# Kernel optimization log

Hardware: AMD Instinct MI355X
Metric: run time of the kernel (lower is better)

Reference implementation:

```python
"""One layer of a bidirectional hybrid encoder trunk (macaron + parallel gated token mixers).

Inputs:
  x          (BATCH, SEQ, D_MODEL) float32 residual stream
  positions  (BATCH, SEQ) int32 absolute token positions (rotary phase)
  parameters stacked with a leading DEPTH axis (final_norm is (D_MODEL,)).
Output:
  (BATCH, SEQ, D_MODEL) float32

Per layer:
  h = h + 1/2 * SwiGLU(RMSNorm(h))                          # macaron half-step FFN (pre)
  n = RMSNorm(h); z = n @ W_in                               # one combined input projection
     z -> [c_q | c_kv | k_rope | u_ssm | gate_attn | gate_ssm]
  attn = MLA(c_q, c_kv, k_rope)  (bidirectional, rotary on decoupled dims)
  ssm  = GLU(GELU(S5_fwd(u) + S5_bwd(u) + D*u))               # bidirectional complex-diagonal SSM
  h = h + (sig(gate_attn)*attn@W_oa + sig(gate_ssm)*ssm@W_os) @ W_out
  h = h + 1/2 * SwiGLU(RMSNorm(h))                          # macaron half-step FFN (post)
out = RMSNorm(h)
"""
import math
import jax, jax.numpy as jnp
from jax import lax

D_MODEL = 1024
BATCH = 8
SEQ = 8192
DEPTH = 1

MLA_HEADS = 8
Q_LORA_RANK = 256
KV_LORA_RANK = 128
QK_NOPE_DIM = 64
QK_ROPE_DIM = 32
V_HEAD_DIM = 64
ROPE_THETA = 10000.0
Q_BLOCK = 128
SSM_GROUP = 16
SSM_GROUPS = 32
SSM_WIDTH = SSM_GROUP * SSM_GROUPS
SSM_STATE = 64
DT_MIN = 0.001
DT_MAX = 0.1
D_FF = 2816
FFN_RES = 0.5
EPS = 1e-6
MAX_POS_OFFSET = 4096

OFF_CQ = 0
OFF_CKV = OFF_CQ + Q_LORA_RANK
OFF_KR = OFF_CKV + KV_LORA_RANK
OFF_U = OFF_KR + QK_ROPE_DIM
OFF_GA = OFF_U + SSM_WIDTH
OFF_GS = OFF_GA + D_MODEL
IN_PROJ = OFF_GS + D_MODEL


def _rmsnorm(x, g):
    x32 = x.astype(jnp.float32)
    y = x32 * lax.rsqrt(jnp.mean(x32 * x32, axis=-1, keepdims=True) + EPS)
    return (y * g.astype(jnp.float32)).astype(x.dtype)


def _swiglu(x, w_gate, w_up, w_down):
    return (jax.nn.silu(x @ w_gate) * (x @ w_up)) @ w_down


def _rope_tables(positions):
    inv_freq = ROPE_THETA ** (-jnp.arange(0, QK_ROPE_DIM, 2, dtype=jnp.float32) / QK_ROPE_DIM)
    ang = positions.astype(jnp.float32)[..., None] * inv_freq
    return jnp.cos(ang), jnp.sin(ang)


def _apply_rope(t, cos, sin):
    half = t.shape[-1] // 2
    cos = cos.astype(t.dtype)
    sin = sin.astype(t.dtype)
    t1, t2 = t[..., :half], t[..., half:]
    return jnp.concatenate([t1 * cos - t2 * sin, t2 * cos + t1 * sin], axis=-1)


def _mla_attention(q_nope, q_rope, k_nope, k_rope, v):
    """Bidirectional MLA attention swept over 128-query blocks.
    q_nope (B,S,H,dn), q_rope (B,S,H,dr), k_nope (B,S,H,dn), k_rope (B,S,dr) shared, v (B,S,H,dv)."""
    b, s, h, _ = q_nope.shape
    dv = v.shape[-1]
    n_blk = s // Q_BLOCK
    scale = (QK_NOPE_DIM + QK_ROPE_DIM) ** -0.5

    def blocks(t):
        return t.reshape((b, n_blk, Q_BLOCK) + t.shape[2:]).swapaxes(0, 1)

    def attend(qs):
        qn, qr = qs
        sc = (jnp.einsum('bqhd,bkhd->bhqk', qn, k_nope)
              + jnp.einsum('bqhr,bkr->bhqk', qr, k_rope))
        p = jax.nn.softmax(sc.astype(jnp.float32) * scale, axis=-1).astype(v.dtype)
        return jnp.einsum('bhqk,bkhd->bqhd', p, v)

    o = lax.map(attend, (blocks(q_nope), blocks(q_rope)))
    return o.swapaxes(0, 1).reshape(b, s, h * dv)


def _ssm_direction(u, lam_re, lam_im, log_dt, b_re, b_im, c_re, c_im, reverse):
    """One direction of the grouped S5 layer, float32.
    u (S,B,G,I) real; lam (G,P); log_dt (G,); b (G,P,I); c (G,I,P). Returns Re(C h) (S,B,G,I)."""
    dt = jnp.exp(log_dt)[:, None]
    mag = jnp.exp(lam_re * dt)
    lb_re = mag * jnp.cos(lam_im * dt)
    lb_im = mag * jnp.sin(lam_im * dt)
    den = lam_re * lam_re + lam_im * lam_im
    nr = lb_re - 1.0
    k_re = (nr * lam_re + lb_im * lam_im) / den
    k_im = (lb_im * lam_re - nr * lam_im) / den
    bb_re = k_re[..., None] * b_re - k_im[..., None] * b_im
    bb_im = k_re[..., None] * b_im + k_im[..., None] * b_re
    x_re = jnp.einsum('sbgi,gpi->sbgp', u, bb_re)
    x_im = jnp.einsum('sbgi,gpi->sbgp', u, bb_im)
    seq = u.shape[0]
    a_re = jnp.broadcast_to(lb_re, (seq, 1) + lb_re.shape)
    a_im = jnp.broadcast_to(lb_im, (seq, 1) + lb_im.shape)

    def combine(e1, e2):
        ar1, ai1, xr1, xi1 = e1
        ar2, ai2, xr2, xi2 = e2
        ar = ar2 * ar1 - ai2 * ai1
        ai = ar2 * ai1 + ai2 * ar1
        xr = ar2 * xr1 - ai2 * xi1 + xr2
        xi = ar2 * xi1 + ai2 * xr1 + xi2
        return (ar, ai, xr, xi)

    _, _, h_re, h_im = lax.associative_scan(combine, (a_re, a_im, x_re, x_im),
                                            reverse=reverse, axis=0)
    return (jnp.einsum('sbgp,gip->sbgi', h_re, c_re)
            - jnp.einsum('sbgp,gip->sbgi', h_im, c_im))


def setup_inputs(seed: int = 0) -> dict:
    key = jax.random.key(seed)
    ks = iter(jax.random.split(key, 48))
    f32 = jnp.float32

    def nrm(shape, fan_in):
        return jax.random.normal(next(ks), shape, f32) * (fan_in ** -0.5)

    def gain(shape):
        return 1.0 + 0.02 * jax.random.normal(next(ks), shape, f32)

    L, D, G, P, I = DEPTH, D_MODEL, SSM_GROUPS, SSM_STATE, SSM_GROUP
    x = jax.random.normal(next(ks), (BATCH, SEQ, D), f32)
    offset = jax.random.randint(next(ks), (BATCH, 1), 0, MAX_POS_OFFSET, dtype=jnp.int32)
    positions = (jnp.arange(SEQ, dtype=jnp.int32)[None, :] + offset).astype(jnp.int32)

    n_idx = jnp.arange(P, dtype=f32)
    lam_re = -0.5 + 0.01 * jax.random.normal(next(ks), (L, 2, G, P), f32)
    lam_im = jnp.pi * n_idx + 0.01 * jax.random.normal(next(ks), (L, 2, G, P), f32)
    log_dt = jax.random.uniform(next(ks), (L, 2, G), f32,
                                minval=math.log(DT_MIN), maxval=math.log(DT_MAX))

    return {
        "x": x,
        "positions": positions,
        "ffn1_norm": gain((L, D)),
        "ffn1_w_gate": nrm((L, D, D_FF), D),
        "ffn1_w_up": nrm((L, D, D_FF), D),
        "ffn1_w_down": nrm((L, D_FF, D), D_FF),
        "mix_norm": gain((L, D)),
        "w_in": nrm((L, D, IN_PROJ), D),
        "q_norm": gain((L, Q_LORA_RANK)),
        "w_uq": nrm((L, Q_LORA_RANK, MLA_HEADS * (QK_NOPE_DIM + QK_ROPE_DIM)), Q_LORA_RANK),
        "kv_norm": gain((L, KV_LORA_RANK)),
        "w_ukv": nrm((L, KV_LORA_RANK, MLA_HEADS * (QK_NOPE_DIM + V_HEAD_DIM)), KV_LORA_RANK),
        "w_o_attn": nrm((L, MLA_HEADS * V_HEAD_DIM, D), MLA_HEADS * V_HEAD_DIM),
        "ssm_lambda_re": lam_re,
        "ssm_lambda_im": lam_im,
        "ssm_log_dt": log_dt,
        "ssm_b_re": nrm((L, 2, G, P, I), 2 * I),
        "ssm_b_im": nrm((L, 2, G, P, I), 2 * I),
        "ssm_c_re": nrm((L, 2, G, I, P), 2 * P),
        "ssm_c_im": nrm((L, 2, G, I, P), 2 * P),
        "ssm_d": jax.random.normal(next(ks), (L, SSM_WIDTH), f32),
        "w_glu": nrm((L, SSM_WIDTH, 2 * SSM_WIDTH), SSM_WIDTH),
        "b_glu": 0.01 * jax.random.normal(next(ks), (L, 2 * SSM_WIDTH), f32),
        "w_o_ssm": nrm((L, SSM_WIDTH, D), SSM_WIDTH),
        "w_out": nrm((L, D, D), D),
        "ffn2_norm": gain((L, D)),
        "ffn2_w_gate": nrm((L, D, D_FF), D),
        "ffn2_w_up": nrm((L, D, D_FF), D),
        "ffn2_w_down": nrm((L, D_FF, D), D_FF),
        "final_norm": gain((D,)),
    }


def reference(x, positions, ffn1_norm, ffn1_w_gate, ffn1_w_up, ffn1_w_down, mix_norm, w_in,
              q_norm, w_uq, kv_norm, w_ukv, w_o_attn, ssm_lambda_re, ssm_lambda_im,
              ssm_log_dt, ssm_b_re, ssm_b_im, ssm_c_re, ssm_c_im, ssm_d, w_glu, b_glu,
              w_o_ssm, w_out, ffn2_norm, ffn2_w_gate, ffn2_w_up, ffn2_w_down, final_norm):
    b, s, _ = x.shape
    f32 = jnp.float32
    cos, sin = _rope_tables(positions)
    h = x
    for l in range(DEPTH):
        h = h + FFN_RES * _swiglu(_rmsnorm(h, ffn1_norm[l]), ffn1_w_gate[l], ffn1_w_up[l], ffn1_w_down[l])

        n = _rmsnorm(h, mix_norm[l])
        z = n @ w_in[l]
        c_q = z[..., OFF_CQ:OFF_CKV]
        c_kv = z[..., OFF_CKV:OFF_KR]
        k_r = z[..., OFF_KR:OFF_U]
        u = z[..., OFF_U:OFF_GA]
        g_attn = z[..., OFF_GA:OFF_GS]
        g_ssm = z[..., OFF_GS:IN_PROJ]

        q = (_rmsnorm(c_q, q_norm[l]) @ w_uq[l]).reshape(b, s, MLA_HEADS, QK_NOPE_DIM + QK_ROPE_DIM)
        q_nope = q[..., :QK_NOPE_DIM]
        q_rope = _apply_rope(q[..., QK_NOPE_DIM:], cos[:, :, None, :], sin[:, :, None, :])
        kv = (_rmsnorm(c_kv, kv_norm[l]) @ w_ukv[l]).reshape(b, s, MLA_HEADS, QK_NOPE_DIM + V_HEAD_DIM)
        k_nope = kv[..., :QK_NOPE_DIM]
        v = kv[..., QK_NOPE_DIM:]
        k_rope = _apply_rope(k_r, cos, sin)
        attn = _mla_attention(q_nope, q_rope, k_nope, k_rope, v)

        u32 = u.astype(f32)
        ug = u32.reshape(b, s, SSM_GROUPS, SSM_GROUP).swapaxes(0, 1)
        y_dirs = []
        for direction, rev in ((0, False), (1, True)):
            y_dirs.append(_ssm_direction(
                ug,
                ssm_lambda_re[l, direction].astype(f32), ssm_lambda_im[l, direction].astype(f32),
                ssm_log_dt[l, direction].astype(f32),
                ssm_b_re[l, direction].astype(f32), ssm_b_im[l, direction].astype(f32),
                ssm_c_re[l, direction].astype(f32), ssm_c_im[l, direction].astype(f32),
                rev))
        y_ssm = (y_dirs[0] + y_dirs[1]).swapaxes(0, 1).reshape(b, s, SSM_WIDTH)
        y_ssm = (y_ssm + ssm_d[l].astype(f32) * u32).astype(x.dtype)
        glu = jax.nn.gelu(y_ssm) @ w_glu[l] + b_glu[l]
        ssm_out = glu[..., :SSM_WIDTH] * jax.nn.sigmoid(glu[..., SSM_WIDTH:])

        merged = (jax.nn.sigmoid(g_attn) * (attn @ w_o_attn[l])
                  + jax.nn.sigmoid(g_ssm) * (ssm_out @ w_o_ssm[l]))
        h = h + merged @ w_out[l]

        h = h + FFN_RES * _swiglu(_rmsnorm(h, ffn2_norm[l]), ffn2_w_gate[l], ffn2_w_up[l], ffn2_w_down[l])
    return _rmsnorm(h, final_norm)
```

## Files before the change

### kernel.hip

```cpp
#include <hip/hip_runtime.h>
#include <hip/hip_cooperative_groups.h>
#include <cstdio>
#include <cstdint>
namespace cg = cooperative_groups;

#define LAS __attribute__((address_space(3)))
#define DI __device__ __forceinline__
typedef unsigned short bf16_t;
typedef short bf16x8 __attribute__((ext_vector_type(8)));
typedef short s16x4 __attribute__((ext_vector_type(4)));
typedef float f32x2 __attribute__((ext_vector_type(2)));
typedef float f32x4 __attribute__((ext_vector_type(4)));
typedef float f32x16 __attribute__((ext_vector_type(16)));
typedef unsigned u32x2 __attribute__((ext_vector_type(2)));
typedef unsigned u32x4 __attribute__((ext_vector_type(4)));
typedef __bf16 bf16x2_t __attribute__((ext_vector_type(2)));

constexpr int NB = 8, SEQ = 8192, T = NB * SEQ, D = 1024, FF = 2816, NH = 8;
constexpr int NIN = 3072;
constexpr int CL = 32, NCH = SEQ / CL;
constexpr int MG = T / CL;
constexpr int KP = 768;
constexpr float EPS = 1e-6f;
constexpr float QSCALE = 0.14724438f;
// ... 375 lines not shown
    }
};

struct Args { const void* in[30]; float* out; unsigned char* ws; };
typedef __attribute__((address_space(4))) const char* kseg_t;
DI const void* karg(int idx) { kseg_t kp = (kseg_t)__builtin_amdgcn_kernarg_segment_ptr(); asm volatile("" : "+s"(kp)); return *(const void* const __attribute__((address_space(4)))*)(kp + idx * 8); }
#define INF(i) ((const float*)karg(i))
#define KOUT ((float*)karg(30))
#define KWS ((unsigned char*)karg(31))
enum { I_X = 0, I_POS, I_N1, I_WG1, I_WU1, I_WD1, I_NMIX, I_WIN, I_QN, I_WUQ, I_KVN, I_WUKV, I_WOA, I_LRE, I_LIM, I_LDT, I_BRE, I_BIM, I_CRE, I_CIM, I_DSK, I_WGLU, I_BGLU, I_WOS, I_WOUT, I_N2, I_WG2, I_WU2, I_WD2, I_NF };

template <class F> DI void prep_item(const F& f, int K, int nblk, bf16_t* WT, LAS float* scr, int item, int lane) {
    const int kb = item / nblk, nb = item % nblk, k0 = 64 * kb, n0 = 32 * nb;
#pragma unroll 8
    for (int i = 0; i < 32; ++i) { const int kk = 2 * i + (lane >> 5); scr[kk * 33 + (lane & 31)] = f(k0 + kk, n0 + (lane & 31)); }
    asm volatile("s_waitcnt lgkmcnt(0)" ::: "memory");
    const int c = lane & 7;
#pragma unroll
    for (int j = 0; j < 4; ++j) { const int n = (lane >> 3) + 8 * j; const LAS float* s = scr + (8 * c) * 33 + n;
        u32x4 o; o.x = pk2(s[0 * 33], s[1 * 33]); o.y = pk2(s[2 * 33], s[3 * 33]); o.z = pk2(s[4 * 33], s[5 * 33]); o.w = pk2(s[6 * 33], s[7 * 33]);
        *(u32x4*)(WT + (size_t)(n0 + n) * K + k0 + 8 * c) = o; }
    asm volatile("s_waitcnt lgkmcnt(0)" ::: "memory");
}
struct FGateUp { const float *wg, *wu, *gain; DI float operator()(int k, int n) const { const int col = (n >> 8) * 128 + (n & 127); const long delta = (n & 128) ? ((const char*)wu - (const char*)wg) : 0l; const float* w = (const float*)((const char*)wg + delta); return w[(size_t)k * FF + col] * gain[k]; } };
struct FPlain { const float* w; int N; DI float operator()(int k, int n) const { return w[(size_t)k * N + n]; } };
struct FWin { const float *w, *gain; DI float operator()(int k, int n) const {
    int src;
    if (n < 384) src = n; else if (n < 416) { const int j = n - 384; src = 384 + (j & 1) * 16 + (j >> 1); } else if (n < 512) src = -1; else src = n - 96;
    return src < 0 ? 0.f : w[(size_t)k * 2976 + src] * gain[k]; } };
struct FWuq { const float *w, *gain; DI float operator()(int k, int n) const { const int h = n / 96, d = n % 96; int src = n; if (d >= 64) { const int j = d - 64; src = h * 96 + 64 + (j & 1) * 16 + (j >> 1); } return w[(size_t)k * 768 + src] * gain[k]; } };
struct FWukv { const float *w, *gain; int off; DI float operator()(int k, int n) const { return w[(size_t)k * 1024 + (n >> 6) * 128 + off + (n & 63)] * gain[k]; } };
struct FWglu { const float* w; DI float operator()(int k, int n) const { return w[(size_t)k * 1024 + ((n >> 7) & 1) * 512 + (n >> 8) * 128 + (n & 127)]; } };

DI void lam_pow(float lre, float lim, float dt, float e, float& pr, float& pi) { const float mag = expf(e * lre * dt), ang = e * (lim * dt); pr = mag * cosf(ang); pi = mag * sinf(ang); }
DI void lam_kfac(float lre, float lim, float dt, float& kr, float& ki) { float br, bi; lam_pow(lre, lim, dt, 1.0f, br, bi); const float den = lre * lre + lim * lim, nr = br - 1.0f; kr = (nr * lre + bi * lim) / den; ki = (bi * lre - nr * lim) / den; }

constexpr int KS_STRIDE = 208, VS_STRIDE = 144, KS_BYTES = 64 * KS_STRIDE, VS_BYTES = 64 * VS_STRIDE, VOFF = 2 * KS_BYTES, NKT = SEQ / 64;
#define ATT_STEP(KTX, LKN, LKR, LVT, WKN, WKR, WVT, sc0, sc1, sn0, sn1) do { const int kt_ = (KTX); \
            if ((kt_) + 3 < NKT) { const size_t k3 = (size_t)((kt_) + 3) * 64; LKN = *(const u32x4*)(gkn + k3 * 512); if (tid < 256) LKR = *(const u32x4*)(gkr + k3 * 32); } \
            if ((kt_) + 2 < NKT) LVT = *(const u32x4*)(gvt + (size_t)((kt_) + 2) * 64); \
            bf16x8 kf[12]; \
            { const LAS unsigned char* kp = lds + ((kt_ + 1) & 1) * KS_BYTES + r * KS_STRIDE + hh * 16; \
            _Pragma("unroll") \
              for (int s = 0; s < 6; ++s) { kf[2 * s] = *(const LAS bf16x8*)(kp + s * 32); kf[2 * s + 1] = *(const LAS bf16x8*)(kp + 32 * KS_STRIDE + s * 32); } } \
            __builtin_amdgcn_sched_barrier(0); \
            float mx = max3f(sc0[0], sc0[1], sc0[2]); \
            _Pragma("unroll") \
            for (int i = 3; i < 15; i += 2) mx = max3f(mx, sc0[i], sc0[i + 1]); \
            mx = max3f(mx, sc0[15], sc1[0]); \
            _Pragma("unroll") \
            for (int i = 1; i < 15; i += 2) mx = max3f(mx, sc1[i], sc1[i + 1]); \
            mx = fmaxf(mx, sc1[15]); \
            mx = fmaxf(mx, __shfl_xor(mx, 32)); \
            const bool up = (kt_ == 0) | (mx > 6.0f); \
            if (__builtin_amdgcn_ballot_w64(up) != 0ull) { \
                const float delta = up ? mx : 0.f, alpha = __builtin_amdgcn_exp2f(-delta); \
                lrun *= alpha; \
            _Pragma("unroll") \
                for (int i = 0; i < 16; ++i) { negm[i] -= delta; sc0[i] -= delta; sc1[i] -= delta; o0[i] *= alpha; o1[i] *= alpha; } \
            } \
            sn0 = negm; sn1 = negm; \
            const LAS unsigned char* vp = lds + VOFF + (kt_ & 1) * VS_BYTES + r * VS_STRIDE + hh * 16; \
            u32x4 vf[8]; \
            _Pragma("unroll") \
            for (int s2 = 0; s2 < 4; ++s2) { vf[2 * s2] = *(const LAS u32x4*)(vp + 32 * s2); vf[2 * s2 + 1] = *(const LAS u32x4*)(vp + 32 * VS_STRIDE + 32 * s2); } \
            _Pragma("unroll") \
            for (int s = 0; s < 6; ++s) { \
                sn0 = __builtin_amdgcn_mfma_f32_32x32x16_bf16(kf[2 * s], qf[s], sn0, 0, 0, 0); \
                sn1 = __builtin_amdgcn_mfma_f32_32x32x16_bf16(kf[2 * s + 1], qf[s], sn1, 0, 0, 0); } \
            \
            float ps = 0.f; \
            _Pragma("unroll") \
            for (int i = 0; i < 16; ++i) { sc0[i] = __builtin_amdgcn_exp2f(sc0[i]); sc1[i] = __builtin_amdgcn_exp2f(sc1[i]); ps += sc0[i] + sc1[i]; } \
            lrun += ps; \
            _Pragma("unroll") \
            for (int s2 = 0; s2 < 4; ++s2) { \
                u32x4 pw; \
                if (s2 < 2) { const int e = 8 * (s2 & 1); pw.x = pk2(sc0[e], sc0[e + 1]); pw.y = pk2(sc0[e + 2], sc0[e + 3]); pw.z = pk2(sc0[e + 4], sc0[e + 5]); pw.w = pk2(sc0[e + 6], sc0[e + 7]); } \
                else { const int e = 8 * (s2 & 1); pw.x = pk2(sc1[e], sc1[e + 1]); pw.y = pk2(sc1[e + 2], sc1[e + 3]); pw.z = pk2(sc1[e + 4], sc1[e + 5]); pw.w = pk2(sc1[e + 6], sc1[e + 7]); } \
                const bf16x8 pf = __builtin_bit_cast(bf16x8, pw); \
                o0 = __builtin_amdgcn_mfma_f32_32x32x16_bf16(__builtin_bit_cast(bf16x8, vf[2 * s2]), pf, o0, 0, 0, 0); \
                o1 = __builtin_amdgcn_mfma_f32_32x32x16_bf16(__builtin_bit_cast(bf16x8, vf[2 * s2 + 1]), pf, o1, 0, 0, 0); } \
            if ((kt_) + 2 < NKT) { *(LAS u32x4*)(lds + ((kt_) & 1) * KS_BYTES + lkn) = WKN; if (tid < 256) *(LAS u32x4*)(lds + ((kt_) & 1) * KS_BYTES + lkr) = WKR; } \
            if ((kt_) + 1 < NKT) { *(LAS u32x2*)(lds + (((kt_) + 1) & 1) * VS_BYTES + lvt) = (u32x2){WVT.x, WVT.y}; *(LAS u32x2*)(lds + (((kt_) + 1) & 1) * VS_BYTES + lvt + 16) = (u32x2){WVT.z, WVT.w}; } \
            __syncthreads(); \
            } while (0)
DI void attn_phase(LAS unsigned char* lds, const int wid, const bf16_t* Q, const bf16_t* Kn, const bf16_t* Kr, const bf16_t* Vt, bf16_t* O, int G, int c) {
    const int lane = lane_id(), tid = wid * 64 + lane, r = lane & 31, hh = lane >> 5;
    for (int it = 0;; ++it) {
        const long L = (long)it * G + c; if (L >= 2048) break;
        const int xcd = (int)(L & 7), idx = (int)(L >> 3), bh = (idx >> 5) * 8 + xcd, qb = idx & 31, b = bh >> 3, h = bh & 7;
        const size_t tok0 = (size_t)b * SEQ;
        const int q0 = qb * 256 + wid * 32;
        bf16x8 qf[6];
        { const bf16_t* qp = Q + (tok0 + q0 + r) * 768 + h * 96 + 8 * hh;
#pragma unroll
          for (int s = 0; s < 6; ++s) qf[s] = *(const bf16x8*)(qp + 16 * s); }
        f32x16 o0, o1, negm;
#pragma unroll
        for (int i = 0; i < 16; ++i) { o0[i] = 0.f; o1[i] = 0.f; negm[i] = 0.f; }
        float lrun = 0.f;
        const int skey = tid >> 3, sch = tid & 7;
        const int rkey = (tid & 255) >> 2, rch = tid & 3;
        const bf16_t* gkn = Kn + (tok0 + skey) * 512 + h * 64 + sch * 8;
        const bf16_t* gkr = Kr + (tok0 + rkey) * 32 + rch * 8;
        const bf16_t* gvt = Vt + (size_t)(h * 64 + skey) * T + tok0 + sch * 8;
        const unsigned lkn = skey * KS_STRIDE + sch * 16, lkr = rkey * KS_STRIDE + 128 + rch * 16, lvt = VOFF + skey * VS_STRIDE + (sch >> 1) * 32 + (sch & 1) * 8;
        u32x4 rkn = *(const u32x4*)gkn, rvt = *(const u32x4*)gvt, rkr = {0u, 0u, 0u, 0u};
        if (tid < 256) rkr = *(const u32x4*)gkr;
        *(LAS u32x4*)(lds + lkn) = rkn; *(LAS u32x2*)(lds + lvt) = (u32x2){rvt.x, rvt.y}; *(LAS u32x2*)(lds + lvt + 16) = (u32x2){rvt.z, rvt.w}; if (tid < 256) *(LAS u32x4*)(lds + lkr) = rkr;
        rkn = *(const u32x4*)(gkn + 64 * 512); if (tid < 256) rkr = *(const u32x4*)(gkr + 64 * 32);
        *(LAS u32x4*)(lds + KS_BYTES + lkn) = rkn; if (tid < 256) *(LAS u32x4*)(lds + KS_BYTES + lkr) = rkr;
        __syncthreads();
        f32x16 sc0 = negm, sc1 = negm, sd0, sd1;
        { const LAS unsigned char* kp = lds + r * KS_STRIDE + hh * 16;
#pragma unroll
          for (int s = 0; s < 6; ++s) {
              const bf16x8 k0 = *(const LAS bf16x8*)(kp + s * 32), k1 = *(const LAS bf16x8*)(kp + 32 * KS_STRIDE + s * 32);
              sc0 = __builtin_amdgcn_mfma_f32_32x32x16_bf16(k0, qf[s], sc0, 0, 0, 0);
              sc1 = __builtin_amdgcn_mfma_f32_32x32x16_bf16(k1, qf[s], sc1, 0, 0, 0); } }
        __syncthreads();
        u32x4 akn = *(const u32x4*)(gkn + (size_t)2 * 64 * 512), avt = *(const u32x4*)(gvt + 64), akr = {0u, 0u, 0u, 0u}, bkn, bkr = {0u, 0u, 0u, 0u}, bvt;
        if (tid < 256) akr = *(const u32x4*)(gkr + (size_t)2 * 64 * 32);
        for (int kt = 0; kt < NKT; kt += 2) {
            ATT_STEP(kt, bkn, bkr, bvt, akn, akr, avt, sc0, sc1, sd0, sd1);
            ATT_STEP(kt + 1, akn, akr, avt, bkn, bkr, bvt, sd0, sd1, sc0, sc1);
        }
        lrun += __shfl_xor(lrun, 32);
        const float inv = 1.0f / lrun;
        bf16_t* op = O + (tok0 + q0 + r) * 512 + h * 64 + 4 * hh;
#pragma unroll
        for (int gq = 0; gq < 4; ++gq) {
            u32x2 w0, w1;
            w0.x = pk2(o0[4 * gq] * inv, o0[4 * gq + 1] * inv); w0.y = pk2(o0[4 * gq + 2] * inv, o0[4 * gq + 3] * inv);
            w1.x = pk2(o1[4 * gq] * inv, o1[4 * gq + 1] * inv); w1.y = pk2(o1[4 * gq + 2] * inv, o1[4 * gq + 3] * inv);
            *(u32x2*)(op + 8 * gq) = w0; *(u32x2*)(op + 32 + 8 * gq) = w1; }
    }
}

#define XB_TMO      128
#define XB_XCNT(j)  (256  + 64 * (j))
#define XB_XSUB(j)  (1280 + 64 * (j))
#define XB_XGEN(j)  (2304 + 64 * (j))
#define XB_TOP      3328
#define XB_TOPGEN   3392
#define XCD_BAR_WORDS 3456
#define XB_SPIN_CAP (1u << 18)

__device__ __forceinline__ unsigned xb_ld(unsigned* p)              { return __hip_atomic_load(p, __ATOMIC_RELAXED, __HIP_MEMORY_SCOPE_AGENT); }
__device__ __forceinline__ unsigned xb_add(unsigned* p, unsigned v) { return __hip_atomic_fetch_add(p, v, __ATOMIC_RELAXED, __HIP_MEMORY_SCOPE_AGENT); }
__device__ __forceinline__ unsigned xb_xcc_id() { return (unsigned)__builtin_amdgcn_s_getreg((3 << 11) | 20) & 0xFu; }
#define XB_SPIN(cond, bar) do { unsigned _sp = 0; while (cond) { __builtin_amdgcn_s_sleep(1); \
    if ((++_sp & 255u) == 0u) { if (xb_ld(&(bar)[XB_TMO])) break; if (_sp > XB_SPIN_CAP) { atomicAdd(&(bar)[XB_TMO], 1u); break; } } } } while (0)

struct XcdBarrier {
    unsigned* bar; unsigned x;
    volatile LAS unsigned* st;
};

__device__ __forceinline__ XcdBarrier xcd_barrier_post(unsigned* bar, volatile LAS unsigned* st, const bool t0) {
    XcdBarrier b; b.bar = bar; b.x = xb_xcc_id(); b.st = st;
    if (t0) (void)xb_add(&bar[XB_XCNT(b.x)], 1u);
    return b;
}
__device__ __forceinline__ void xcd_barrier_complete(unsigned* bar, unsigned x, unsigned& nloc, unsigned& nx) {
    const unsigned G = gridDim.x * gridDim.y * gridDim.z;
    unsigned sum, cnt, mine, sp = 0u;
    for (;;) {
        sum = 0u; cnt = 0u; mine = 0u;
// ... 33 lines not shown
        }
    }
    __syncthreads();
}

constexpr int LDS_BYTES = 147456;
#define WSB(off) ((bf16_t*)(KWS + (off)))
#define WSF(off) ((float*)(KWS + (off)))
#define SSQ(k) (WSF(O_SSQ) + (size_t)(k) * T)
__global__ void __launch_bounds__(512, 2) fwd_megakernel(Args args_unused) {
    extern __shared__ __attribute__((aligned(16))) unsigned char lds_raw[];
    LAS unsigned char* lds = (LAS unsigned char*)lds_raw;
    cg::grid_group grid = cg::this_grid();
    const int wid_s = __builtin_amdgcn_readfirstlane((int)threadIdx.x >> 6);
#define BAR_ST ((volatile LAS unsigned*)(lds + 131072 + 64))
#define T0 (wid_s == 0 && lane_id() == 0)
    if (T0) { BAR_ST[0] = 0u; BAR_ST[1] = 0u; }
    __syncthreads();
    (void)xcd_barrier_post((unsigned*)(KWS + O_CTL), BAR_ST, T0);
#define GRID_BAR() do { XcdBarrier b_; b_.bar = (unsigned*)(KWS + O_CTL); b_.x = xb_xcc_id(); b_.st = BAR_ST; xcd_barrier(b_, T0); } while (0)
#define TID (wid_s * 64 + lane_id())
#define LANE (lane_id())
#define WID (wid_s)
#define GG ((int)gridDim.x)
#define CC ((int)blockIdx.x)
#define GW (CC * 8 + WID)
#define NGW (GG * 8)
#define GT ((long)CC * 512 + TID)
#define NGT ((long)GG * 512)

    {
        { float* z = SSQ(1); for (long i = GT; i < 5L * T; i += NGT) z[i] = 0.f; }
        { const float* x = INF(I_X); bf16_t* hb = WSB(O_HB); float* ssq1 = SSQ(0); const int lane = LANE;
          for (int row = GW; row < T; row += NGW) {
            const f32x4* xr = (const f32x4*)(x + (size_t)row * D) + lane; f32x4 v[4]; float s = 0.f;
#pragma unroll
            for (int j = 0; j < 4; ++j) { v[j] = xr[64 * j]; s += (v[j][0] * v[j][0] + v[j][1] * v[j][1]) + (v[j][2] * v[j][2] + v[j][3] * v[j][3]); }
            s = wave_sum(s); if (lane == 0) ssq1[row] = s;
            u32x2* o8 = (u32x2*)(hb + (size_t)row * D) + lane;
#pragma unroll
            for (int j = 0; j < 4; ++j) { u32x2 w; w.x = pk2(v[j][0], v[j][1]); w.y = pk2(v[j][2], v[j][3]); o8[64 * j] = w; }
          } }
        { const int* pos = (const int*)karg(I_POS); f32x2* rope = (f32x2*)(KWS + O_ROPE);
          for (long i = GT; i < (long)T * 16; i += NGT) { const int t = (int)(i >> 4), fi = (int)(i & 15);
            const float invf = (float)exp2(-(double)fi * 0.83048202372184058696); const float ang = (float)pos[t] * invf;
            rope[i] = (f32x2){cosf(ang), sinf(ang)}; } }
        {
            const int lane = LANE; LAS float* scr = (LAS float*)(lds + WID * 16384);
            constexpr int I_GU = 16 * 176, I_D = 44 * 32, I_IN = 16 * 96, I_UQ = 4 * 24, I_UK = 2 * 16, I_OA = 8 * 32, I_OUT = 16 * 32;
            constexpr int NITEMS = 2 * I_GU + 2 * I_D + I_IN + I_UQ + 2 * I_UK + 3 * I_OA + I_OUT;
            for (int it = GW; it < NITEMS; it += NGW) {
                int r = it;
                if (r < I_GU) { prep_item(FGateUp{INF(I_WG1), INF(I_WU1), INF(I_N1)}, D, 176, WSB(O_WGU1), scr, r, lane); continue; } r -= I_GU;
                if (r < I_GU) { prep_item(FGateUp{INF(I_WG2), INF(I_WU2), INF(I_N2)}, D, 176, WSB(O_WGU2), scr, r, lane); continue; } r -= I_GU;
                if (r < I_D) { prep_item(FPlain{INF(I_WD1), D}, FF, 32, WSB(O_WD1), scr, r, lane); continue; } r -= I_D;
                if (r < I_D) { prep_item(FPlain{INF(I_WD2), D}, FF, 32, WSB(O_WD2), scr, r, lane); continue; } r -= I_D;
                if (r < I_IN) { prep_item(FWin{INF(I_WIN), INF(I_NMIX)}, D, 96, WSB(O_WIN), scr, r, lane); continue; } r -= I_IN;
                if (r < I_UQ) { prep_item(FWuq{INF(I_WUQ), INF(I_QN)}, 256, 24, WSB(O_WUQ), scr, r, lane); continue; } r -= I_UQ;
                if (r < I_UK) { prep_item(FWukv{INF(I_WUKV), INF(I_KVN), 0}, 128, 16, WSB(O_WUK), scr, r, lane); continue; } r -= I_UK;
                if (r < I_UK) { prep_item(FWukv{INF(I_WUKV), INF(I_KVN), 64}, 128, 16, WSB(O_WUV), scr, r, lane); continue; } r -= I_UK;
                if (r < I_OA) { prep_item(FPlain{INF(I_WOA), D}, 512, 32, WSB(O_WOA), scr, r, lane); continue; } r -= I_OA;
                if (r < I_OA) { prep_item(FWglu{INF(I_WGLU)}, 512, 32, WSB(O_WGLU), scr, r, lane); continue; } r -= I_OA;
                if (r < I_OA) { prep_item(FPlain{INF(I_WOS), D}, 512, 32, WSB(O_WOS), scr, r, lane); continue; } r -= I_OA;
                prep_item(FPlain{INF(I_WOUT), D}, D, 32, WSB(O_WOUT), scr, r, lane);
            }
        }
        { const float *ilre = INF(I_LRE), *ilim = INF(I_LIM), *ildt = INF(I_LDT), *ibre = INF(I_BRE), *ibim = INF(I_BIM), *icre = INF(I_CRE), *icim = INF(I_CIM); float* kt = WSF(O_KT);
          for (long it = GT; it < 131072; it += NGT) {
            const int pq = (int)it & 3, i = ((int)it >> 2) & 15, d = ((int)it >> 6) & 31, dir = ((int)it >> 11) & 1, g = (int)it >> 12, dg = dir * 32 + g;
            const float dt = expf(ildt[dg]); float a16[16];
#pragma unroll
            for (int q = 0; q < 16; ++q) a16[q] = 0.f;
            for (int p = pq * 16; p < pq * 16 + 16; ++p) {
                const float lre = ilre[dg * 64 + p], lim = ilim[dg * 64 + p]; float kr_, ki_, pr, pi;
// ... 10 lines not shown
            for (int q = 0; q < 16; ++q) { a16[q] += __shfl_xor(a16[q], 1); a16[q] += __shfl_xor(a16[q], 2); }
            f32x4* o = (f32x4*)(kt + ((size_t)(g * 2 + dir) * 32 + d) * 256 + i * 16);
            if (pq == 0) {
#pragma unroll
            for (int q = 0; q < 4; ++q) o[q] = (f32x4){a16[4 * q], a16[4 * q + 1], a16[4 * q + 2], a16[4 * q + 3]}; }
          }
          bf16_t* wst = WSB(O_WST);
          for (long it = GT; it < 262144; it += NGT) {
            const int j = (int)it & 31, n = ((int)it >> 5) & 255, g = (int)it >> 13, dir = n >> 7, p = (n & 127) >> 1, ri = n & 1, dg = dir * 32 + g;
            const float dt = expf(ildt[dg]), lre = ilre[dg * 64 + p], lim = ilim[dg * 64 + p]; float kr_, ki_, pr, pi;
            lam_kfac(lre, lim, dt, kr_, ki_); lam_pow(lre, lim, dt, (float)(dir == 0 ? 31 - j : j), pr, pi);
            const float gr = pr * kr_ - pi * ki_, gi = pr * ki_ + pi * kr_;
            const f32x4* br = (const f32x4*)(ibre + (size_t)(dg * 64 + p) * 16); const f32x4* bi = (const f32x4*)(ibim + (size_t)(dg * 64 + p) * 16);
            f32x4 v[4];
#pragma unroll
            for (int q = 0; q < 4; ++q) { const f32x4 x = br[q], y = bi[q]; v[q] = ri ? (gr * y + gi * x) : (gr * x - gi * y); }
            u32x4* o = (u32x4*)(wst + ((size_t)g * 256 + n) * 512 + j * 16);
            o[0] = pack8(v[0], v[1]); o[1] = pack8(v[2], v[3]);
          }
          bf16_t* wss2 = WSB(O_WSS2);
          for (long it = GT; it < 262144; it += NGT) {
            const int pc = (int)it & 7, dir = ((int)it >> 3) & 1, n = ((int)it >> 4) & 511, g = (int)it >> 13, tau = n >> 4, i = n & 15, dg = dir * 32 + g;
            const float dt = expf(ildt[dg]), e = (float)(dir == 0 ? tau + 1 : 32 - tau); float v[16];
#pragma unroll
            for (int q = 0; q < 8; ++q) { const int p = pc * 8 + q; float pr, pi; lam_pow(ilre[dg * 64 + p], ilim[dg * 64 + p], dt, e, pr, pi);
                const float cr = icre[(dg * 16 + i) * 64 + p], ci = icim[(dg * 16 + i) * 64 + p];
                v[2 * q] = cr * pr - ci * pi; v[2 * q + 1] = -(cr * pi + ci * pr); }
            u32x4* o = (u32x4*)(wss2 + ((size_t)g * 512 + n) * KP + 512 + dir * 128 + pc * 16);
            u32x4 w0, w1; w0.x = pk2(v[0], v[1]); w0.y = pk2(v[2], v[3]); w0.z = pk2(v[4], v[5]); w0.w = pk2(v[6], v[7]); w1.x = pk2(v[8], v[9]); w1.y = pk2(v[10], v[11]); w1.z = pk2(v[12], v[13]); w1.w = pk2(v[14], v[15]);
            o[0] = w0; o[1] = w1;
          }
          float* al = WSF(O_AL);
          for (long it = GT; it < 4096; it += NGT) { const int p = (int)it & 63, dir = ((int)it >> 6) & 1, g = (int)it >> 7, dg = dir * 32 + g; float pr, pi;
            lam_pow(ilre[dg * 64 + p], ilim[dg * 64 + p], expf(ildt[dg]), 32.0f, pr, pi); al[it * 2] = pr; al[it * 2 + 1] = pi; }
        }
    }
    if (GG == 0x7fffffff) grid.sync();
    GRID_BAR();

    { const float* kt = WSF(O_KT); const float* dsk = INF(I_DSK); bf16_t* wss2 = WSB(O_WSS2);
      for (long it = GT; it < 524288; it += NGT) {
        const int j = (int)it & 31, n = ((int)it >> 5) & 511, g = (int)it >> 14, tau = n >> 4, i = n & 15;
        f32x4 v[4];
#pragma unroll
        for (int q = 0; q < 4; ++q) v[q] = (f32x4){0.f, 0.f, 0.f, 0.f};
        if (j <= tau) { const f32x4* s = (const f32x4*)(kt + ((size_t)(g * 2 + 0) * 32 + (tau - j)) * 256 + i * 16);
#pragma unroll
            for (int q = 0; q < 4; ++q) v[q] += s[q]; }
        if (j >= tau) { const f32x4* s = (const f32x4*)(kt + ((size_t)(g * 2 + 1) * 32 + (j - tau)) * 256 + i * 16);
#pragma unroll
            for (int q = 0; q < 4; ++q) v[q] += s[q]; }
        if (j == tau) { const float dv = dsk[g * 16 + i];
#pragma unroll
            for (int q = 0; q < 4; ++q)
#pragma unroll
                for (int e = 0; e < 4; ++e) if (4 * q + e == i) v[q][e] += dv; }
        u32x4* o = (u32x4*)(wss2 + ((size_t)g * 512 + n) * KP + j * 16);
        o[0] = pack8(v[0], v[1]); o[1] = pack8(v[2], v[3]);
      } }
    { pg8::Gemm g{WSB(O_HB), WSB(O_WGU1), D, D, D, 0, 0}; pg8::Order S; S.init(T / 256, 22, 1, GG, CC); EpiSwiglu E{SSQ(0), WSB(O_ACT)}; pg8::gemm_phase(lds, wid_s, g, S, E); }
    GRID_BAR();
    { pg8::Gemm g{WSB(O_ACT), WSB(O_WD1), FF, FF, FF, 0, 0}; pg8::Order S; S.init(T / 256, 4, 1, GG, CC); EpiResid E{INF(I_X), WSF(O_H), 0.5f, WSB(O_HB), SSQ(1)}; pg8::gemm_phase(lds, wid_s, g, S, E); }
    GRID_BAR();
    { pg8::Gemm g{WSB(O_HB), WSB(O_WIN), D, D, D, 0, 0}; pg8::Order S; S.init(T / 256, 12, 1, GG, CC); EpiWin E{SSQ(0), (const f32x2*)(KWS + O_ROPE), KWS, (bf16_t*)KOUT}; pg8::gemm_phase(lds, wid_s, g, S, E); }
    GRID_BAR();
    { pg8::Gemm g{WSB(O_CQ), WSB(O_WUQ), 256, 256, 256, 0, 0}; pg8::Order S; S.init(T / 256, 3, 1, GG, CC); EpiQ E{SSQ(2), (const f32x2*)(KWS + O_ROPE), WSB(O_Q)}; pg8::gemm_phase(lds, wid_s, g, S, E); }
    { pg8::Gemm g{WSB(O_CKV), WSB(O_WUK), 128, 128, 128, 0, 0}; pg8::Order S; S.init(T / 256, 2, 1, GG, CC); EpiRowScale E{SSQ(3), 1.0f / 128, WSB(O_KN), 512}; pg8::gemm_phase(lds, wid_s, g, S, E); }
// ... 67 lines not shown
```

Before: 5.239 ms.

## Switch attention to 16x16x32 MFMA tiles, fast trig in SSM prep, dual-row x load

Attention inner loop moves from 32x32x16 MFMA tiles to 16x16x32 tiles with two 16-query subtiles per wave. The V LDS layout and the per-row max/sum reductions change to match, and the cross-lane reduction now only runs when a rescale is needed. SSM parameter prep uses hardware fast exp/sin/cos with range reduction, keeping the exact path for the 32-step power. The initial x-to-bf16 conversion loop handles two rows per wave iteration to raise memory-level parallelism. Fast trig may lose some accuracy.

```diff
diff --git a/kernel.hip b/kernel.hip
--- a/kernel.hip
+++ b/kernel.hip
@@ -431,109 +431,109 @@
 struct FWukv { const float *w, *gain; int off; DI float operator()(int k, int n) const { return w[(size_t)k * 1024 + (n >> 6) * 128 + off + (n & 63)] * gain[k]; } };
 struct FWglu { const float* w; DI float operator()(int k, int n) const { return w[(size_t)k * 1024 + ((n >> 7) & 1) * 512 + (n >> 8) * 128 + (n & 127)]; } };
 
-DI void lam_pow(float lre, float lim, float dt, float e, float& pr, float& pi) { const float mag = expf(e * lre * dt), ang = e * (lim * dt); pr = mag * cosf(ang); pi = mag * sinf(ang); }
+DI void lam_pow_exact(float lre, float lim, float dt, float e, float& pr, float& pi) { const float mag = expf(e * lre * dt), ang = e * (lim * dt); pr = mag * cosf(ang); pi = mag * sinf(ang); }
+DI void lam_pow(float lre, float lim, float dt, float e, float& pr, float& pi) { const float mag = __expf(e * lre * dt); const float tu = __builtin_amdgcn_fractf(e * (lim * dt) * 0.15915494309189535f); pr = mag * __builtin_amdgcn_cosf(tu); pi = mag * __builtin_amdgcn_sinf(tu); }
 DI void lam_kfac(float lre, float lim, float dt, float& kr, float& ki) { float br, bi; lam_pow(lre, lim, dt, 1.0f, br, bi); const float den = lre * lre + lim * lim, nr = br - 1.0f; kr = (nr * lre + bi * lim) / den; ki = (bi * lre - nr * lim) / den; }
 
 constexpr int KS_STRIDE = 208, VS_STRIDE = 144, KS_BYTES = 64 * KS_STRIDE, VS_BYTES = 64 * VS_STRIDE, VOFF = 2 * KS_BYTES, NKT = SEQ / 64;
-#define ATT_STEP(KTX, LKN, LKR, LVT, WKN, WKR, WVT, sc0, sc1, sn0, sn1) do { const int kt_ = (KTX); \
-            if ((kt_) + 3 < NKT) { const size_t k3 = (size_t)((kt_) + 3) * 64; LKN = *(const u32x4*)(gkn + k3 * 512); if (tid < 256) LKR = *(const u32x4*)(gkr + k3 * 32); } \
-            if ((kt_) + 2 < NKT) LVT = *(const u32x4*)(gvt + (size_t)((kt_) + 2) * 64); \
-            bf16x8 kf[12]; \
-            { const LAS unsigned char* kp = lds + ((kt_ + 1) & 1) * KS_BYTES + r * KS_STRIDE + hh * 16; \
+#define MFMA16(a_, b_, c_) __builtin_amdgcn_mfma_f32_16x16x32_bf16((a_), (b_), (c_), 0, 0, 0)
+#define ATT_STEP(KTX, LKN, LKR, LVT, WKN, WKR, WVT, sc, sn) do { const int kt_ = (KTX); \
+            if (kt_ + 3 < NKT) { const size_t k3 = (size_t)(kt_ + 3) * 64; LKN = *(const u32x4*)(gkn + k3 * 512); if (tid < 256) LKR = *(const u32x4*)(gkr + k3 * 32); } \
+            if (kt_ + 2 < NKT) LVT = *(const u32x4*)(gvt + (size_t)(kt_ + 2) * 64); \
+            float mx0 = max3f(sc[0][0][0], sc[0][0][1], sc[0][0][2]), mx1 = max3f(sc[0][1][0], sc[0][1][1], sc[0][1][2]); \
+            mx0 = max3f(mx0, sc[0][0][3], sc[1][0][0]); mx1 = max3f(mx1, sc[0][1][3], sc[1][1][0]); \
             _Pragma("unroll") \
-              for (int s = 0; s < 6; ++s) { kf[2 * s] = *(const LAS bf16x8*)(kp + s * 32); kf[2 * s + 1] = *(const LAS bf16x8*)(kp + 32 * KS_STRIDE + s * 32); } } \
-            __builtin_amdgcn_sched_barrier(0); \
-            float mx = max3f(sc0[0], sc0[1], sc0[2]); \
-            _Pragma("unroll") \
-            for (int i = 3; i < 15; i += 2) mx = max3f(mx, sc0[i], sc0[i + 1]); \
-            mx = max3f(mx, sc0[15], sc1[0]); \
-            _Pragma("unroll") \
-            for (int i = 1; i < 15; i += 2) mx = max3f(mx, sc1[i], sc1[i + 1]); \
-            mx = fmaxf(mx, sc1[15]); \
-            mx = fmaxf(mx, __shfl_xor(mx, 32)); \
-            const bool up = (kt_ == 0) | (mx > 6.0f); \
-            if (__builtin_amdgcn_ballot_w64(up) != 0ull) { \
-                const float delta = up ? mx : 0.f, alpha = __builtin_amdgcn_exp2f(-delta); \
-                lrun *= alpha; \
-            _Pragma("unroll") \
-                for (int i = 0; i < 16; ++i) { negm[i] -= delta; sc0[i] -= delta; sc1[i] -= delta; o0[i] *= alpha; o1[i] *= alpha; } \
+            for (int t4 = 1; t4 < 4; ++t4) { mx0 = max3f(mx0, sc[t4][0][1], sc[t4][0][2]); mx1 = max3f(mx1, sc[t4][1][1], sc[t4][1][2]); \
+                if (t4 < 3) { mx0 = max3f(mx0, sc[t4][0][3], sc[t4 + 1][0][0]); mx1 = max3f(mx1, sc[t4][1][3], sc[t4 + 1][1][0]); } else { mx0 = fmaxf(mx0, sc[3][0][3]); mx1 = fmaxf(mx1, sc[3][1][3]); } } \
+            const bool up_ = (kt_ == 0) | (mx0 > 6.0f) | (mx1 > 6.0f); \
+            if (__builtin_amdgcn_ballot_w64(up_) != 0ull) {     \
+                mx0 = fmaxf(mx0, __shfl_xor(mx0, 16)); mx0 = fmaxf(mx0, __shfl_xor(mx0, 32)); mx1 = fmaxf(mx1, __shfl_xor(mx1, 16)); mx1 = fmaxf(mx1, __shfl_xor(mx1, 32)); \
+                const float d0 = ((kt_ == 0) | (mx0 > 6.0f)) ? mx0 : 0.f, d1 = ((kt_ == 0) | (mx1 > 6.0f)) ? mx1 : 0.f; \
+                const float a0 = __builtin_amdgcn_exp2f(-d0), a1 = __builtin_amdgcn_exp2f(-d1); \
+                l0 *= a0; l1 *= a1; negm0 -= d0; negm1 -= d1; \
+                _Pragma("unroll") \
+                for (int t4 = 0; t4 < 4; ++t4) { sc[t4][0] -= d0; sc[t4][1] -= d1; oacc[t4][0] *= a0; oacc[t4][1] *= a1; } \
             } \
-            sn0 = negm; sn1 = negm; \
-            const LAS unsigned char* vp = lds + VOFF + (kt_ & 1) * VS_BYTES + r * VS_STRIDE + hh * 16; \
-            u32x4 vf[8]; \
-            _Pragma("unroll") \
-            for (int s2 = 0; s2 < 4; ++s2) { vf[2 * s2] = *(const LAS u32x4*)(vp + 32 * s2); vf[2 * s2 + 1] = *(const LAS u32x4*)(vp + 32 * VS_STRIDE + 32 * s2); } \
-            _Pragma("unroll") \
-            for (int s = 0; s < 6; ++s) { \
-                sn0 = __builtin_amdgcn_mfma_f32_32x32x16_bf16(kf[2 * s], qf[s], sn0, 0, 0, 0); \
-                sn1 = __builtin_amdgcn_mfma_f32_32x32x16_bf16(kf[2 * s + 1], qf[s], sn1, 0, 0, 0); } \
-            \
-            float ps = 0.f; \
-            _Pragma("unroll") \
-            for (int i = 0; i < 16; ++i) { sc0[i] = __builtin_amdgcn_exp2f(sc0[i]); sc1[i] = __builtin_amdgcn_exp2f(sc1[i]); ps += sc0[i] + sc1[i]; } \
-            lrun += ps; \
-            _Pragma("unroll") \
-            for (int s2 = 0; s2 < 4; ++s2) { \
-                u32x4 pw; \
-                if (s2 < 2) { const int e = 8 * (s2 & 1); pw.x = pk2(sc0[e], sc0[e + 1]); pw.y = pk2(sc0[e + 2], sc0[e + 3]); pw.z = pk2(sc0[e + 4], sc0[e + 5]); pw.w = pk2(sc0[e + 6], sc0[e + 7]); } \
-                else { const int e = 8 * (s2 & 1); pw.x = pk2(sc1[e], sc1[e + 1]); pw.y = pk2(sc1[e + 2], sc1[e + 3]); pw.z = pk2(sc1[e + 4], sc1[e + 5]); pw.w = pk2(sc1[e + 6], sc1[e + 7]); } \
-                const bf16x8 pf = __builtin_bit_cast(bf16x8, pw); \
-                o0 = __builtin_amdgcn_mfma_f32_32x32x16_bf16(__builtin_bit_cast(bf16x8, vf[2 * s2]), pf, o0, 0, 0, 0); \
-                o1 = __builtin_amdgcn_mfma_f32_32x32x16_bf16(__builtin_bit_cast(bf16x8, vf[2 * s2 + 1]), pf, o1, 0, 0, 0); } \
-            if ((kt_) + 2 < NKT) { *(LAS u32x4*)(lds + ((kt_) & 1) * KS_BYTES + lkn) = WKN; if (tid < 256) *(LAS u32x4*)(lds + ((kt_) & 1) * KS_BYTES + lkr) = WKR; } \
-            if ((kt_) + 1 < NKT) { *(LAS u32x2*)(lds + (((kt_) + 1) & 1) * VS_BYTES + lvt) = (u32x2){WVT.x, WVT.y}; *(LAS u32x2*)(lds + (((kt_) + 1) & 1) * VS_BYTES + lvt + 16) = (u32x2){WVT.z, WVT.w}; } \
+            { const LAS unsigned char* kp = lds + ((kt_ + 1) & 1) * KS_BYTES + r16 * KS_STRIDE + qd * 16; \
+              _Pragma("unroll") \
+              for (int t4 = 0; t4 < 4; ++t4) { sn[t4][0] = negm0; sn[t4][1] = negm1; } \
+              _Pragma("unroll") \
+              for (int ks = 0; ks < 3; ++ks) \
+              _Pragma("unroll") \
+                for (int t4 = 0; t4 < 4; ++t4) { const bf16x8 kf = *(const LAS bf16x8*)(kp + t4 * 16 * KS_STRIDE + ks * 64); \
+                    sn[t4][0] = MFMA16(kf, qf[0][ks], sn[t4][0]); sn[t4][1] = MFMA16(kf, qf[1][ks], sn[t4][1]); } } \
+            { f32x4 p0 = {0.f, 0.f, 0.f, 0.f}, p1 = {0.f, 0.f, 0.f, 0.f}; \
+              _Pragma("unroll") \
+              for (int t4 = 0; t4 < 4; ++t4) \
+              _Pragma("unroll") \
+                for (int e = 0; e < 4; ++e) { sc[t4][0][e] = __builtin_amdgcn_exp2f(sc[t4][0][e]); sc[t4][1][e] = __builtin_amdgcn_exp2f(sc[t4][1][e]); p0[e] += sc[t4][0][e]; p1[e] += sc[t4][1][e]; } \
+              l0 += (p0[0] + p0[1]) + (p0[2] + p0[3]); l1 += (p1[0] + p1[1]) + (p1[2] + p1[3]); } \
+            { const LAS unsigned char* vp = lds + VOFF + (kt_ & 1) * VS_BYTES + r16 * VS_STRIDE + qd * 16; \
+              _Pragma("unroll") \
+              for (int kp2 = 0; kp2 < 2; ++kp2) { \
+                  u32x4 w0, w1; \
+                  w0.x = pk2(sc[2 * kp2][0][0], sc[2 * kp2][0][1]); w0.y = pk2(sc[2 * kp2][0][2], sc[2 * kp2][0][3]); w0.z = pk2(sc[2 * kp2 + 1][0][0], sc[2 * kp2 + 1][0][1]); w0.w = pk2(sc[2 * kp2 + 1][0][2], sc[2 * kp2 + 1][0][3]); \
+                  w1.x = pk2(sc[2 * kp2][1][0], sc[2 * kp2][1][1]); w1.y = pk2(sc[2 * kp2][1][2], sc[2 * kp2][1][3]); w1.z = pk2(sc[2 * kp2 + 1][1][0], sc[2 * kp2 + 1][1][1]); w1.w = pk2(sc[2 * kp2 + 1][1][2], sc[2 * kp2 + 1][1][3]); \
+                  const bf16x8 pf0 = __builtin_bit_cast(bf16x8, w0), pf1 = __builtin_bit_cast(bf16x8, w1); \
+                  _Pragma("unroll") \
+                  for (int dt = 0; dt < 4; ++dt) { const bf16x8 vf = *(const LAS bf16x8*)(vp + dt * 16 * VS_STRIDE + kp2 * 64); \
+                      oacc[dt][0] = MFMA16(vf, pf0, oacc[dt][0]); oacc[dt][1] = MFMA16(vf, pf1, oacc[dt][1]); } } } \
+            if (kt_ + 2 < NKT) { *(LAS u32x4*)(lds + (kt_ & 1) * KS_BYTES + lkn) = WKN; if (tid < 256) *(LAS u32x4*)(lds + (kt_ & 1) * KS_BYTES + lkr) = WKR; } \
+            if (kt_ + 1 < NKT) { *(LAS u32x2*)(lds + ((kt_ + 1) & 1) * VS_BYTES + lvt) = (u32x2){WVT.x, WVT.y}; *(LAS u32x2*)(lds + ((kt_ + 1) & 1) * VS_BYTES + lvt + 16) = (u32x2){WVT.z, WVT.w}; } \
             __syncthreads(); \
             } while (0)
 DI void attn_phase(LAS unsigned char* lds, const int wid, const bf16_t* Q, const bf16_t* Kn, const bf16_t* Kr, const bf16_t* Vt, bf16_t* O, int G, int c) {
-    const int lane = lane_id(), tid = wid * 64 + lane, r = lane & 31, hh = lane >> 5;
+    const int lane = lane_id(), tid = wid * 64 + lane, r16 = lane & 15, qd = lane >> 4;
     for (int it = 0;; ++it) {
         const long L = (long)it * G + c; if (L >= 2048) break;
         const int xcd = (int)(L & 7), idx = (int)(L >> 3), bh = (idx >> 5) * 8 + xcd, qb = idx & 31, b = bh >> 3, h = bh & 7;
         const size_t tok0 = (size_t)b * SEQ;
         const int q0 = qb * 256 + wid * 32;
-        bf16x8 qf[6];
-        { const bf16_t* qp = Q + (tok0 + q0 + r) * 768 + h * 96 + 8 * hh;
-#pragma unroll
-          for (int s = 0; s < 6; ++s) qf[s] = *(const bf16x8*)(qp + 16 * s); }
-        f32x16 o0, o1, negm;
-#pragma unroll
-        for (int i = 0; i < 16; ++i) { o0[i] = 0.f; o1[i] = 0.f; negm[i] = 0.f; }
-        float lrun = 0.f;
+        bf16x8 qf[2][3];
+#pragma unroll
+        for (int qt = 0; qt < 2; ++qt) { const bf16_t* qp = Q + (tok0 + q0 + 16 * qt + r16) * 768 + h * 96 + 8 * qd;
+#pragma unroll
+          for (int ks = 0; ks < 3; ++ks) qf[qt][ks] = *(const bf16x8*)(qp + 32 * ks); }
+        f32x4 oacc[4][2], sa[4][2], sb[4][2];
+        f32x4 negm0 = {0.f, 0.f, 0.f, 0.f}, negm1 = {0.f, 0.f, 0.f, 0.f};
+#pragma unroll
+        for (int t4 = 0; t4 < 4; ++t4) { oacc[t4][0] = (f32x4){0.f, 0.f, 0.f, 0.f}; oacc[t4][1] = (f32x4){0.f, 0.f, 0.f, 0.f}; }
+        float l0 = 0.f, l1 = 0.f;
         const int skey = tid >> 3, sch = tid & 7;
         const int rkey = (tid & 255) >> 2, rch = tid & 3;
         const bf16_t* gkn = Kn + (tok0 + skey) * 512 + h * 64 + sch * 8;
         const bf16_t* gkr = Kr + (tok0 + rkey) * 32 + rch * 8;
         const bf16_t* gvt = Vt + (size_t)(h * 64 + skey) * T + tok0 + sch * 8;
-        const unsigned lkn = skey * KS_STRIDE + sch * 16, lkr = rkey * KS_STRIDE + 128 + rch * 16, lvt = VOFF + skey * VS_STRIDE + (sch >> 1) * 32 + (sch & 1) * 8;
+        const unsigned lkn = skey * KS_STRIDE + sch * 16, lkr = rkey * KS_STRIDE + 128 + rch * 16, lvt = VOFF + skey * VS_STRIDE + (sch >> 2) * 64 + ((sch & 1) * 4 + ((sch >> 1) & 1)) * 8;
         u32x4 rkn = *(const u32x4*)gkn, rvt = *(const u32x4*)gvt, rkr = {0u, 0u, 0u, 0u};
         if (tid < 256) rkr = *(const u32x4*)gkr;
         *(LAS u32x4*)(lds + lkn) = rkn; *(LAS u32x2*)(lds + lvt) = (u32x2){rvt.x, rvt.y}; *(LAS u32x2*)(lds + lvt + 16) = (u32x2){rvt.z, rvt.w}; if (tid < 256) *(LAS u32x4*)(lds + lkr) = rkr;
         rkn = *(const u32x4*)(gkn + 64 * 512); if (tid < 256) rkr = *(const u32x4*)(gkr + 64 * 32);
         *(LAS u32x4*)(lds + KS_BYTES + lkn) = rkn; if (tid < 256) *(LAS u32x4*)(lds + KS_BYTES + lkr) = rkr;
         __syncthreads();
-        f32x16 sc0 = negm, sc1 = negm, sd0, sd1;
-        { const LAS unsigned char* kp = lds + r * KS_STRIDE + hh * 16;
-#pragma unroll
-          for (int s = 0; s < 6; ++s) {
-              const bf16x8 k0 = *(const LAS bf16x8*)(kp + s * 32), k1 = *(const LAS bf16x8*)(kp + 32 * KS_STRIDE + s * 32);
-              sc0 = __builtin_amdgcn_mfma_f32_32x32x16_bf16(k0, qf[s], sc0, 0, 0, 0);
-              sc1 = __builtin_amdgcn_mfma_f32_32x32x16_bf16(k1, qf[s], sc1, 0, 0, 0); } }
+        { const LAS unsigned char* kp = lds + r16 * KS_STRIDE + qd * 16;
+#pragma unroll
+          for (int t4 = 0; t4 < 4; ++t4) { sa[t4][0] = negm0; sa[t4][1] = negm1; }
+#pragma unroll
+          for (int ks = 0; ks < 3; ++ks)
+#pragma unroll
+            for (int t4 = 0; t4 < 4; ++t4) { const bf16x8 kf = *(const LAS bf16x8*)(kp + t4 * 16 * KS_STRIDE + ks * 64);
+                sa[t4][0] = MFMA16(kf, qf[0][ks], sa[t4][0]); sa[t4][1] = MFMA16(kf, qf[1][ks], sa[t4][1]); } }
         __syncthreads();
         u32x4 akn = *(const u32x4*)(gkn + (size_t)2 * 64 * 512), avt = *(const u32x4*)(gvt + 64), akr = {0u, 0u, 0u, 0u}, bkn, bkr = {0u, 0u, 0u, 0u}, bvt;
         if (tid < 256) akr = *(const u32x4*)(gkr + (size_t)2 * 64 * 32);
         for (int kt = 0; kt < NKT; kt += 2) {
-            ATT_STEP(kt, bkn, bkr, bvt, akn, akr, avt, sc0, sc1, sd0, sd1);
-            ATT_STEP(kt + 1, akn, akr, avt, bkn, bkr, bvt, sd0, sd1, sc0, sc1);
-        }
-        lrun += __shfl_xor(lrun, 32);
-        const float inv = 1.0f / lrun;
-        bf16_t* op = O + (tok0 + q0 + r) * 512 + h * 64 + 4 * hh;
-#pragma unroll
-        for (int gq = 0; gq < 4; ++gq) {
-            u32x2 w0, w1;
-            w0.x = pk2(o0[4 * gq] * inv, o0[4 * gq + 1] * inv); w0.y = pk2(o0[4 * gq + 2] * inv, o0[4 * gq + 3] * inv);
-            w1.x = pk2(o1[4 * gq] * inv, o1[4 * gq + 1] * inv); w1.y = pk2(o1[4 * gq + 2] * inv, o1[4 * gq + 3] * inv);
-            *(u32x2*)(op + 8 * gq) = w0; *(u32x2*)(op + 32 + 8 * gq) = w1; }
+            ATT_STEP(kt, bkn, bkr, bvt, akn, akr, avt, sa, sb);
+            ATT_STEP(kt + 1, akn, akr, avt, bkn, bkr, bvt, sb, sa);
+        }
+        l0 += __shfl_xor(l0, 16); l0 += __shfl_xor(l0, 32); l1 += __shfl_xor(l1, 16); l1 += __shfl_xor(l1, 32);
+        const float inv0 = 1.0f / l0, inv1 = 1.0f / l1;
+#pragma unroll
+        for (int qt = 0; qt < 2; ++qt) { const float inv = qt ? inv1 : inv0;
+            bf16_t* op = O + (tok0 + q0 + 16 * qt + r16) * 512 + h * 64 + 4 * qd;
+#pragma unroll
+            for (int dt = 0; dt < 4; ++dt) { u32x2 w; w.x = pk2(oacc[dt][qt][0] * inv, oacc[dt][qt][1] * inv); w.y = pk2(oacc[dt][qt][2] * inv, oacc[dt][qt][3] * inv);
+                *(u32x2*)(op + 16 * dt) = w; } }
     }
 }
 
@@ -633,14 +633,22 @@
     {
         { float* z = SSQ(1); for (long i = GT; i < 5L * T; i += NGT) z[i] = 0.f; }
         { const float* x = INF(I_X); bf16_t* hb = WSB(O_HB); float* ssq1 = SSQ(0); const int lane = LANE;
-          for (int row = GW; row < T; row += NGW) {
-            const f32x4* xr = (const f32x4*)(x + (size_t)row * D) + lane; f32x4 v[4]; float s = 0.f;
-#pragma unroll
-            for (int j = 0; j < 4; ++j) { v[j] = xr[64 * j]; s += (v[j][0] * v[j][0] + v[j][1] * v[j][1]) + (v[j][2] * v[j][2] + v[j][3] * v[j][3]); }
-            s = wave_sum(s); if (lane == 0) ssq1[row] = s;
+          for (int row = GW; row < T; row += 2 * NGW) {
+            const int row2 = row + NGW; const bool has2 = row2 < T;
+            const f32x4* xr = (const f32x4*)(x + (size_t)row * D) + lane; const f32x4* xq = (const f32x4*)(x + (size_t)(has2 ? row2 : row) * D) + lane;
+            f32x4 v[4], w[4]; float s = 0.f, s2 = 0.f;
+#pragma unroll
+            for (int j = 0; j < 4; ++j) { v[j] = xr[64 * j]; w[j] = xq[64 * j]; }
+#pragma unroll
+            for (int j = 0; j < 4; ++j) { s += (v[j][0] * v[j][0] + v[j][1] * v[j][1]) + (v[j][2] * v[j][2] + v[j][3] * v[j][3]); s2 += (w[j][0] * w[j][0] + w[j][1] * w[j][1]) + (w[j][2] * w[j][2] + w[j][3] * w[j][3]); }
+            s = wave_sum(s); s2 = wave_sum(s2);
+            if (lane == 0) { ssq1[row] = s; if (has2) ssq1[row2] = s2; }
             u32x2* o8 = (u32x2*)(hb + (size_t)row * D) + lane;
 #pragma unroll
-            for (int j = 0; j < 4; ++j) { u32x2 w; w.x = pk2(v[j][0], v[j][1]); w.y = pk2(v[j][2], v[j][3]); o8[64 * j] = w; }
+            for (int j = 0; j < 4; ++j) { u32x2 t; t.x = pk2(v[j][0], v[j][1]); t.y = pk2(v[j][2], v[j][3]); o8[64 * j] = t; }
+            if (has2) { u32x2* o9 = (u32x2*)(hb + (size_t)row2 * D) + lane;
+#pragma unroll
+              for (int j = 0; j < 4; ++j) { u32x2 t; t.x = pk2(w[j][0], w[j][1]); t.y = pk2(w[j][2], w[j][3]); o9[64 * j] = t; } }
           } }
         { const int* pos = (const int*)karg(I_POS); f32x2* rope = (f32x2*)(KWS + O_ROPE);
           for (long i = GT; i < (long)T * 16; i += NGT) { const int t = (int)(i >> 4), fi = (int)(i & 15);
@@ -717,7 +725,7 @@
           }
           float* al = WSF(O_AL);
           for (long it = GT; it < 4096; it += NGT) { const int p = (int)it & 63, dir = ((int)it >> 6) & 1, g = (int)it >> 7, dg = dir * 32 + g; float pr, pi;
-            lam_pow(ilre[dg * 64 + p], ilim[dg * 64 + p], expf(ildt[dg]), 32.0f, pr, pi); al[it * 2] = pr; al[it * 2 + 1] = pi; }
+            lam_pow_exact(ilre[dg * 64 + p], ilim[dg * 64 + p], expf(ildt[dg]), 32.0f, pr, pi); al[it * 2] = pr; al[it * 2 + 1] = pi; }
         }
     }
     if (GG == 0x7fffffff) grid.sync();
```

Result: no change. 5.190 ms (-0.9%).
